# Performance work log

Measured on AMD Instinct MI355X. Metric: run time of the kernel, lower is better.

The kernel has to match this reference:

```python
"""One inference step of a hybrid decoder trunk (DEPTH layers) serving two request groups with shared weights.

Each layer: pre-RMSNorm -> single combined input projection whose columns are partitioned between
(A) an HGRN2 gated linear recurrence with state expansion (8 heads, 128x128 state per head) and
(B) an S5-style complex-diagonal state-space layer (64 channel groups of 16, 64-dim complex state each, GLU out);
the two head-group outputs are concatenated and sent through one output projection, plain residual add;
then pre-RMSNorm -> squared-ReLU MLP (hidden 4*D_MODEL) -> residual add. A final RMSNorm closes the trunk.

Inputs:
  x_prompt    (BATCH, SEQ, D_MODEL)          new sequences, positions 0..SEQ-1, zero initial state
  x_sample    (DEC_BATCH, DEC_SEQ, D_MODEL)  new tokens at positions PAST_LEN..PAST_LEN+DEC_SEQ-1
  state_hgrn  (DEPTH, DEC_BATCH, H_A, DK, DV)  HGRN2 recurrent matrix state per head
  state_s5_re (DEPTH, DEC_BATCH, G_B, P_STATE) real part of S5 complex state per channel group
  state_s5_im (DEPTH, DEC_BATCH, G_B, P_STATE) imaginary part
  followed by the weights.
Outputs (tuple):
  y_prompt          (BATCH, SEQ, D_MODEL)
  y_sample          (DEC_BATCH, DEC_SEQ, D_MODEL)
  new_hgrn_prompt   (DEPTH, BATCH, H_A, DK, DV)
  new_s5_re_prompt  (DEPTH, BATCH, G_B, P_STATE)
  new_s5_im_prompt  (DEPTH, BATCH, G_B, P_STATE)
  new_hgrn_sample   (DEPTH, DEC_BATCH, H_A, DK, DV)
  new_s5_re_sample  (DEPTH, DEC_BATCH, G_B, P_STATE)
  new_s5_im_sample  (DEPTH, DEC_BATCH, G_B, P_STATE)
"""
import math
import jax
import jax.numpy as jnp
from jax import lax

D_MODEL = 2048
BATCH = 4
SEQ = 2048
DEPTH = 1
DEC_BATCH = 128
DEC_SEQ = 4

MIX_WIDTH = D_MODEL
W_A = MIX_WIDTH // 2
W_B = MIX_WIDTH - W_A
HGRN_EXPAND = 128
H_A = W_A // HGRN_EXPAND
DK = HGRN_EXPAND
DV = W_A // H_A
CHUNK = 64
S5_GROUP = 16
G_B = W_B // S5_GROUP
P_STATE = 64
D_FF = 4 * D_MODEL
IN_COLS = 4 * W_A + W_B
EPS = 1e-6


def rmsnorm(x, g):
    xf = x.astype(jnp.float32)
    var = jnp.mean(xf * xf, axis=-1, keepdims=True)
    return xf * lax.rsqrt(var + EPS) * g.astype(jnp.float32)


def hgrn2_recurrence(q, k, v, logf, s0):
    """S_t = diag(f_t) S_{t-1} + k_t v_t^T, o_t = S_t^T q_t, evaluated chunk by chunk.
    q, k, logf: (B, T, H, DK); v: (B, T, H, DV); s0: (B, H, DK, DV)."""
    b, t = q.shape[0], q.shape[1]
    c = min(CHUNK, t)
    n = -(-t // c)
    pad = n * c - t
    if pad:
        padw = ((0, 0), (0, pad), (0, 0), (0, 0))
        q, k, v, logf = [jnp.pad(a, padw) for a in (q, k, v, logf)]

    def to_chunks(a):
        return jnp.moveaxis(a.reshape(b, n, c, a.shape[2], a.shape[3]), 1, 0)

    qc, kc, vc, gc = map(to_chunks, (q, k, v, logf))
    causal = jnp.tril(jnp.ones((c, c), dtype=bool))[None, :, :, None, None]

    def step(s, inp):
        qi, ki, vi, gi = inp
        bcum = jnp.cumsum(gi, axis=1)
        o_inter = jnp.einsum('bthk,bhkv->bthv', qi * jnp.exp(bcum), s)
        diff = bcum[:, :, None] - bcum[:, None, :]
        decay = jnp.exp(jnp.where(causal, diff, -jnp.inf))
        scores = jnp.einsum('bthk,bshk,btshk->bhts', qi, ki, decay)
        o_intra = jnp.einsum('bhts,bshv->bthv', scores, vi)
        b_last = bcum[:, -1]
        k_dec = ki * jnp.exp(b_last[:, None] - bcum)
        s_new = jnp.exp(b_last)[..., None] * s + jnp.einsum('bshk,bshv->bhkv', k_dec, vi)
        return s_new, o_inter + o_intra

    s_final, oc = lax.scan(step, s0, (qc, kc, vc, gc))
    o = jnp.moveaxis(oc, 0, 1).reshape(b, n * c, H_A, DV)[:, :t]
    return o, s_final


def hgrn2_mixer(q_pre, f_pre, i_pre, g_pre, lb, norm_g, s0):
    bsz, t, _ = q_pre.shape
    q = jax.nn.silu(q_pre)
    f = lb + (1.0 - lb) * jax.nn.sigmoid(f_pre)
    k = 1.0 - f
    logf = jnp.log(f)
    o, s_new = hgrn2_recurrence(q.reshape(bsz, t, H_A, DK), k.reshape(bsz, t, H_A, DK),
                                i_pre.reshape(bsz, t, H_A, DV), logf.reshape(bsz, t, H_A, DK), s0)
    o = rmsnorm(o.reshape(bsz, t, W_A), norm_g) * jax.nn.silu(g_pre)
    return o, s_new


def s5_mixer(u, a_re, a_im, b_re, b_im, c_re, c_im, d, log_step, glu_w, glu_b, x0_re, x0_im):
    """u: (B, T, W_B); x0_*: (B, G_B, P_STATE). Complex arithmetic on separate real / imaginary arrays."""
    bsz, t, _ = u.shape
    f32 = jnp.float32
    a_re = a_re.astype(f32)
    a_im = a_im.astype(f32)
    dt = jnp.exp(log_step.astype(f32))[:, None]
    mag = jnp.exp(a_re * dt)
    lam_re, lam_im = mag * jnp.cos(a_im * dt), mag * jnp.sin(a_im * dt)
    den = a_re * a_re + a_im * a_im
    nr, ni = lam_re - 1.0, lam_im
    r_re = (nr * a_re + ni * a_im) / den
    r_im = (ni * a_re - nr * a_im) / den
    b_re = b_re.astype(f32)
    b_im = b_im.astype(f32)
    bb_re = r_re[..., None] * b_re - r_im[..., None] * b_im
    bb_im = r_re[..., None] * b_im + r_im[..., None] * b_re
    ug = u.reshape(bsz, t, G_B, S5_GROUP)
    bu_re = jnp.einsum('btgc,gpc->btgp', ug, bb_re)
    bu_im = jnp.einsum('btgc,gpc->btgp', ug, bb_im)
    bu_re = bu_re.at[:, 0].add(lam_re * x0_re - lam_im * x0_im)
    bu_im = bu_im.at[:, 0].add(lam_re * x0_im + lam_im * x0_re)
    a_el_re = jnp.broadcast_to(lam_re, bu_re.shape)
    a_el_im = jnp.broadcast_to(lam_im, bu_im.shape)

    def combine(e1, e2):
        a1r, a1i, b1r, b1i = e1
        a2r, a2i, b2r, b2i = e2
        return (a2r * a1r - a2i * a1i, a2r * a1i + a2i * a1r,
                a2r * b1r - a2i * b1i + b2r, a2r * b1i + a2i * b1r + b2i)

    _, _, xr, xi = lax.associative_scan(combine, (a_el_re, a_el_im, bu_re, bu_im), axis=1)
    y = (jnp.einsum('btgp,gcp->btgc', xr, c_re.astype(f32))
         - jnp.einsum('btgp,gcp->btgc', xi, c_im.astype(f32)))
    y = y.reshape(bsz, t, W_B) + d.astype(f32) * u
    y = jax.nn.gelu(y)
    y = y * jax.nn.sigmoid(y @ glu_w.astype(f32) + glu_b.astype(f32))
    return y, xr[:, -1], xi[:, -1]


def trunk_layer(x, s_hgrn0, x0_re, x0_im, lb, w_in, w_out, norm1_g, norm2_g, hgrn_norm_g,
                s5_a_re, s5_a_im, s5_b_re, s5_b_im, s5_c_re, s5_c_im, s5_d, s5_log_step,
                glu_w, glu_b, mlp_up, mlp_down):
    h = rmsnorm(x, norm1_g)
    proj = h @ w_in.astype(jnp.float32)
    q_pre, f_pre, i_pre, g_pre, u = jnp.split(proj, [W_A, 2 * W_A, 3 * W_A, 4 * W_A], axis=-1)
    o_a, s_a = hgrn2_mixer(q_pre, f_pre, i_pre, g_pre, lb, hgrn_norm_g, s_hgrn0.astype(jnp.float32))
    o_b, xr, xi = s5_mixer(u, s5_a_re, s5_a_im, s5_b_re, s5_b_im, s5_c_re, s5_c_im, s5_d,
                           s5_log_step, glu_w, glu_b,
                           x0_re.astype(jnp.float32), x0_im.astype(jnp.float32))
    mix = jnp.concatenate([o_a, o_b], axis=-1) @ w_out.astype(jnp.float32)
    x = x + mix.astype(x.dtype)
    h2 = rmsnorm(x, norm2_g)
    ff = jnp.square(jax.nn.relu(h2 @ mlp_up.astype(jnp.float32))) @ mlp_down.astype(jnp.float32)
    x = x + ff.astype(x.dtype)
    return x, s_a, xr, xi


def setup_inputs(seed: int = 0) -> dict:
    key = jax.random.key(seed)
    ks = jax.random.split(key, 32)
    f32 = jnp.float32
    nrm = lambda k, shape, s: jax.random.normal(k, shape, f32) * s
    n_idx = jnp.arange(P_STATE, dtype=f32)
    return {
        "x_prompt": nrm(ks[0], (BATCH, SEQ, D_MODEL), 1.0),
        "x_sample": nrm(ks[1], (DEC_BATCH, DEC_SEQ, D_MODEL), 1.0),
        "state_hgrn": nrm(ks[2], (DEPTH, DEC_BATCH, H_A, DK, DV), 0.5),
        "state_s5_re": nrm(ks[3], (DEPTH, DEC_BATCH, G_B, P_STATE), 0.1),
        "state_s5_im": nrm(ks[4], (DEPTH, DEC_BATCH, G_B, P_STATE), 0.1),
        "w_in": nrm(ks[5], (DEPTH, D_MODEL, IN_COLS), D_MODEL ** -0.5),
        "w_out": nrm(ks[6], (DEPTH, MIX_WIDTH, D_MODEL), MIX_WIDTH ** -0.5),
        "norm1_g": 1.0 + nrm(ks[7], (DEPTH, D_MODEL), 0.01),
        "norm2_g": 1.0 + nrm(ks[8], (DEPTH, D_MODEL), 0.01),
        "hgrn_lb_logits": nrm(ks[9], (DEPTH + 1, W_A), 0.1),
        "hgrn_norm_g": 1.0 + nrm(ks[10], (DEPTH, W_A), 0.01),
        "s5_a_re": -0.5 + nrm(ks[11], (DEPTH, G_B, P_STATE), 0.01),
        "s5_a_im": math.pi * n_idx + nrm(ks[12], (DEPTH, G_B, P_STATE), 0.01),
        "s5_b_re": nrm(ks[13], (DEPTH, G_B, P_STATE, S5_GROUP), (2 * S5_GROUP) ** -0.5),
        "s5_b_im": nrm(ks[14], (DEPTH, G_B, P_STATE, S5_GROUP), (2 * S5_GROUP) ** -0.5),
        "s5_c_re": nrm(ks[15], (DEPTH, G_B, S5_GROUP, P_STATE), P_STATE ** -0.5),
        "s5_c_im": nrm(ks[16], (DEPTH, G_B, S5_GROUP, P_STATE), P_STATE ** -0.5),
        "s5_d": nrm(ks[17], (DEPTH, W_B), 1.0),
        "s5_log_step": jax.random.uniform(ks[18], (DEPTH, G_B), f32, math.log(0.001), math.log(0.1)),
        "glu_w": nrm(ks[19], (DEPTH, W_B, W_B), W_B ** -0.5),
        "glu_b": nrm(ks[20], (DEPTH, W_B), 0.01),
        "mlp_up": nrm(ks[21], (DEPTH, D_MODEL, D_FF), D_MODEL ** -0.5),
        "mlp_down": nrm(ks[22], (DEPTH, D_FF, D_MODEL), D_FF ** -0.5),
        "final_norm_g": 1.0 + nrm(ks[23], (D_MODEL,), 0.01),
    }


def reference(x_prompt, x_sample, state_hgrn, state_s5_re, state_s5_im, w_in, w_out, norm1_g, norm2_g,
              hgrn_lb_logits, hgrn_norm_g, s5_a_re, s5_a_im, s5_b_re, s5_b_im, s5_c_re, s5_c_im, s5_d,
              s5_log_step, glu_w, glu_b, mlp_up, mlp_down, final_norm_g):
    f32 = jnp.float32
    lb_all = jnp.cumsum(jax.nn.softmax(hgrn_lb_logits.astype(f32), axis=0), axis=0)
    bp = x_prompt.shape[0]
    xp, xs = x_prompt, x_sample
    hp_list, rp_list, ip_list, hs_list, rs_list, is_list = [], [], [], [], [], []
    for l in range(DEPTH):
        shared = (lb_all[l], w_in[l], w_out[l], norm1_g[l], norm2_g[l], hgrn_norm_g[l],
                  s5_a_re[l], s5_a_im[l], s5_b_re[l], s5_b_im[l], s5_c_re[l], s5_c_im[l], s5_d[l],
                  s5_log_step[l], glu_w[l], glu_b[l], mlp_up[l], mlp_down[l])
        xp, sh_p, sr_p, si_p = trunk_layer(
            xp, jnp.zeros((bp, H_A, DK, DV), f32), jnp.zeros((bp, G_B, P_STATE), f32),
            jnp.zeros((bp, G_B, P_STATE), f32), *shared)
        xs, sh_s, sr_s, si_s = trunk_layer(xs, state_hgrn[l], state_s5_re[l], state_s5_im[l], *shared)
        hp_list.append(sh_p); rp_list.append(sr_p); ip_list.append(si_p)
        hs_list.append(sh_s); rs_list.append(sr_s); is_list.append(si_s)
    y_prompt = rmsnorm(xp, final_norm_g).astype(x_prompt.dtype)
    y_sample = rmsnorm(xs, final_norm_g).astype(x_sample.dtype)
    new_hgrn_prompt = jnp.stack(hp_list)
    new_s5_re_prompt = jnp.stack(rp_list)
    new_s5_im_prompt = jnp.stack(ip_list)
    new_hgrn_sample = jnp.stack(hs_list)
    new_s5_re_sample = jnp.stack(rs_list)
    new_s5_im_sample = jnp.stack(is_list)
    return (y_prompt, y_sample, new_hgrn_prompt, new_s5_re_prompt, new_s5_im_prompt,
            new_hgrn_sample, new_s5_re_sample, new_s5_im_sample)
```

## Files before the change

### kernel.hip

```cpp
#include <hip/hip_runtime.h>
#include <hip/hip_cooperative_groups.h>
#include <cstdio>
#include <cstdint>
namespace cg = cooperative_groups;

#define LAS __attribute__((address_space(3)))
typedef unsigned short bf16_t;
typedef short bf16x8 __attribute__((ext_vector_type(8)));
typedef float f32x4 __attribute__((ext_vector_type(4)));
typedef float f32x2 __attribute__((ext_vector_type(2)));
typedef unsigned u32x4 __attribute__((ext_vector_type(4)));
typedef unsigned u32x2 __attribute__((ext_vector_type(2)));

__device__ __forceinline__ unsigned cvt_pk_bf16(float lo, float hi) { unsigned r; asm volatile("v_cvt_pk_bf16_f32 %0, %1, %2" : "=v"(r) : "v"(lo), "v"(hi)); return r; }
__device__ __forceinline__ float bf_lo(unsigned w) { return __uint_as_float(w << 16); }
__device__ __forceinline__ float bf_hi(unsigned w) { return __uint_as_float(w & 0xffff0000u); }
__device__ __forceinline__ float bf2f(bf16_t v) { return __uint_as_float(((unsigned)v) << 16); }
__device__ __forceinline__ bf16_t f2bf(float f) { return (bf16_t)(cvt_pk_bf16(f, 0.f) & 0xffffu); }
__device__ __forceinline__ float sigm_f(float v) { return __builtin_amdgcn_rcpf(1.f + __expf(-v)); }
__device__ __forceinline__ float silu_f(float v) { return v * __builtin_amdgcn_rcpf(1.f + __expf(-v)); }
__device__ __forceinline__ float gelu_tanh_f(float v) { const float u = 1.5957691216057308f * (v + 0.044715f * v * v * v); return v * __builtin_amdgcn_rcpf(1.f + __expf(-u)); }
__device__ __forceinline__ float wave_sum(float v) {
#pragma unroll
    for (int o = 1; o < 64; o <<= 1) v += __shfl_xor(v, o);
// ... 244 lines not shown
            for (int bj = 0; bj < 2; ++bj) { const int col = colt + bj * HALF; const f32x4 v0 = acc[ai][bj][m][0] + *(const f32x4*)(xr + col), v1 = acc[ai][bj][m][1] + *(const f32x4*)(xr + col + 4);
                *(f32x4*)(X1 + (size_t)row * DM + col) = v0; *(f32x4*)(X1 + (size_t)row * DM + col + 4) = v1;
                *(u32x4*)(A2 + (size_t)row * DM + col) = EPI_PK8(v0, v1);
                ss += (v0[0] * v0[0] + v0[1] * v0[1]) + (v0[2] * v0[2] + v0[3] * v0[3]) + (v1[0] * v1[0] + v1[1] * v1[1]) + (v1[2] * v1[2] + v1[3] * v1[3]); }
            ss += __shfl_xor(ss, 16); ss += __shfl_xor(ss, 32);
            if (fq == 0) atomicAdd(SS2 + row, ss); }
    }
};
struct EpiUp {
    static constexpr bool PERM = true, AFTER_DRAIN = false;
    const float* SS2; bf16_t* H;
    __device__ __forceinline__ void operator()(const f32x4 (&acc)[2][2][4][2], const Unit& u, int wr, int wc, int fr, int fq) const {
        const int colt = u.pn * BM + wc * 32 + 8 * fq;
        EPI_FOR_ROWS { const int row = EPI_ROW;
            const float rs = rsqrtf(SS2[row] * (1.f / DM) + 1e-6f);
#pragma unroll
            for (int bj = 0; bj < 2; ++bj) { f32x4 v0 = acc[ai][bj][m][0] * rs, v1 = acc[ai][bj][m][1] * rs;
#pragma unroll
                for (int j = 0; j < 4; ++j) { const float a = fmaxf(v0[j], 0.f), b = fmaxf(v1[j], 0.f); v0[j] = a * a; v1[j] = b * b; }
                *(u32x4*)(H + (size_t)row * DFF + colt + bj * HALF) = EPI_PK8(v0, v1); } }
    }
};
struct EpiDown {
    static constexpr bool PERM = true, AFTER_DRAIN = false;
    bf16_t* PART;
    __device__ __forceinline__ void operator()(const f32x4 (&acc)[2][2][4][2], const Unit& u, int wr, int wc, int fr, int fq) const {
        const int colt = u.pn * BM + wc * 32 + 8 * fq;
        EPI_FOR_ROWS { const int row = EPI_ROW;
#pragma unroll
            for (int bj = 0; bj < 2; ++bj) *(u32x4*)(PART + ((size_t)u.z * NTOK + row) * DM + colt + bj * HALF) = EPI_PK8(acc[ai][bj][m][0], acc[ai][bj][m][1]); }
    }
};
}
__device__ __forceinline__ void transpose_item(const float* W, int K, int N, bf16_t* WT, LAS float* scr, int item, int lane, const float* kscale) {
    const int nblk = N / 32, kb = item / nblk, nb = item % nblk, k0 = 64 * kb, n0 = 32 * nb;
#pragma unroll 8
    for (int i = 0; i < 32; ++i) { const int kk = 2 * i + (lane >> 5); float v = W[(size_t)(k0 + kk) * N + n0 + (lane & 31)]; if (kscale) v *= kscale[k0 + kk]; scr[kk * 33 + (lane & 31)] = v; }
    LDS_WAIT();
    const int c = lane & 7;
#pragma unroll
    for (int j = 0; j < 4; ++j) { const int n = (lane >> 3) + 8 * j; const LAS float* s = scr + (8 * c) * 33 + n;
        u32x4 o; o.x = cvt_pk_bf16(s[0 * 33], s[1 * 33]); o.y = cvt_pk_bf16(s[2 * 33], s[3 * 33]); o.z = cvt_pk_bf16(s[4 * 33], s[5 * 33]); o.w = cvt_pk_bf16(s[6 * 33], s[7 * 33]);
        *(u32x4*)(WT + (size_t)(n0 + n) * K + k0 + 8 * c) = o; }
    LDS_WAIT();
}
__device__ __forceinline__ void rms_row_bf16(const float* xrow, const float* g, bf16_t* orow, int lane) {
    const f32x4* xr = (const f32x4*)xrow + lane; f32x4 v[8]; float s = 0.f;
#pragma unroll
    for (int j = 0; j < 8; ++j) { v[j] = xr[64 * j]; s += (v[j][0] * v[j][0] + v[j][1] * v[j][1]) + (v[j][2] * v[j][2] + v[j][3] * v[j][3]); }
    const float rstd = rsqrtf(wave_sum(s) * (1.f / DM) + 1e-6f);
    const f32x4* gr = (const f32x4*)g + lane; u32x2* o8 = (u32x2*)orow + lane;
#pragma unroll
    for (int j = 0; j < 8; ++j) { const f32x4 gv = gr[64 * j]; o8[64 * j] = (u32x2){cvt_pk_bf16(v[j][0] * rstd * gv[0], v[j][1] * rstd * gv[1]), cvt_pk_bf16(v[j][2] * rstd * gv[2], v[j][3] * rstd * gv[3])}; }
}

__device__ __forceinline__ void s5_table_item(int g, int q, const float* a_re, const float* a_im, const float* b_re, const float* b_im, const float* c_re, const float* c_im, const float* dd, const float* log_step,
                                              bf16_t* TB, bf16_t* GT, float* LAMT, float* BBT, LAS float* L, int tid) {
    LAS float* LAMR = L; LAS float* LAMI = L + 2112; LAS float* BBR = L + 4224; LAS float* BBI = L + 5248; LAS float* CR = L + 6272; LAS float* CI = L + 7296; LAS float* KQ = L + 8320;
    const float dt = __expf(log_step[g]);
    for (int idx = tid; idx < 2112; idx += 512) { const int j = idx >> 6, p = idx & 63; const float are = a_re[g * 64 + p], aim = a_im[g * 64 + p];
        const float mag = __expf((float)j * are * dt); const float rev = (float)j * (aim * dt) * 0.15915494309189535f; const float fr = rev - rintf(rev);
        LAMR[idx] = mag * cosf(fr * 6.283185307179586f); LAMI[idx] = mag * sinf(fr * 6.283185307179586f); }
    for (int idx = tid; idx < 1024; idx += 512) { const int p = idx >> 4; const float are = a_re[g * 64 + p], aim = a_im[g * 64 + p];
        const float mag = __expf(are * dt); const float rev = (aim * dt) * 0.15915494309189535f; const float fr = rev - rintf(rev);
        const float lr = mag * cosf(fr * 6.283185307179586f), li = mag * sinf(fr * 6.283185307179586f);
        const float den = are * are + aim * aim, nr = lr - 1.f, ni = li, rr = (nr * are + ni * aim) / den, ri = (ni * are - nr * aim) / den;
        const float br = b_re[g * 1024 + idx], bi = b_im[g * 1024 + idx]; BBR[idx] = rr * br - ri * bi; BBI[idx] = rr * bi + ri * br;
        CR[idx] = c_re[g * 1024 + idx]; CI[idx] = c_im[g * 1024 + idx]; }
    __syncthreads();
    {
        const int cc = tid & 255, jh = tid >> 8, c = cc >> 4, c1 = cc & 15; float a4[4] = {0.f, 0.f, 0.f, 0.f};
        for (int p = 0; p < 64; ++p) { const float cr = CR[c * 64 + p], ci = CI[c * 64 + p], br = BBR[p * 16 + c1], bi = BBI[p * 16 + c1]; const float cbr = cr * br - ci * bi, cbi = cr * bi + ci * br;
#pragma unroll
            for (int e = 0; e < 4; ++e) { const int j = 8 * q + 4 * jh + e; a4[e] += LAMR[j * 64 + p] * cbr - LAMI[j * 64 + p] * cbi; } }
#pragma unroll
        for (int e = 0; e < 4; ++e) { const int j = 8 * q + 4 * jh + e; KQ[(4 * jh + e) * 256 + cc] = a4[e] + ((j == 0 && c == c1) ? dd[g * 16 + c] : 0.f); }
    }
    __syncthreads();
    bf16_t* TBg = TB + (size_t)g * 512 * 640;
    for (int idx = tid; idx < 4096; idx += 512) {
        const int jl = idx >> 9, t = (idx >> 4) & 31, c = idx & 15, j = 8 * q + jl;
        if (t >= j) { const LAS float* k = KQ + jl * 256 + c * 16; u32x4 w0, w1;
            w0.x = cvt_pk_bf16(k[0], k[1]); w0.y = cvt_pk_bf16(k[2], k[3]); w0.z = cvt_pk_bf16(k[4], k[5]); w0.w = cvt_pk_bf16(k[6], k[7]);
            w1.x = cvt_pk_bf16(k[8], k[9]); w1.y = cvt_pk_bf16(k[10], k[11]); w1.z = cvt_pk_bf16(k[12], k[13]); w1.w = cvt_pk_bf16(k[14], k[15]);
            u32x4* d = (u32x4*)(TBg + (size_t)(t * 16 + c) * 640 + (t - j) * 16); d[0] = w0; d[1] = w1; } }
    for (int idx = tid; idx < 4096; idx += 512) {
        const int tl = idx >> 9, c = (idx >> 5) & 15, s = idx & 31, t = 8 * q + tl;
        if (s > t) { u32x4* d = (u32x4*)(TBg + (size_t)(t * 16 + c) * 640 + s * 16); d[0] = (u32x4){0u, 0u, 0u, 0u}; d[1] = (u32x4){0u, 0u, 0u, 0u}; } }
    for (int idx = tid; idx < 16384; idx += 512) {
        const int p = idx & 63, ri = (idx >> 6) & 1, c = (idx >> 7) & 15, tl = idx >> 11, t = 8 * q + tl;
        const float lr = LAMR[(t + 1) * 64 + p], li = LAMI[(t + 1) * 64 + p], cr = CR[c * 64 + p], ci = CI[c * 64 + p];
        const float val = ri == 0 ? (cr * lr - ci * li) : -(cr * li + ci * lr);
        TBg[(size_t)(t * 16 + c) * 640 + 512 + ri * 64 + p] = f2bf(val); }
    bf16_t* GTg = GT + (size_t)g * 256 * 512;
    for (int idx = tid; idx < 16384; idx += 512) {
        const int sc = idx & 511, s = sc >> 4, c1 = sc & 15, r = 32 * q + (idx >> 9), ri = r >> 6, p = r & 63;
        const float lr = LAMR[(31 - s) * 64 + p], li = LAMI[(31 - s) * 64 + p], br = BBR[p * 16 + c1], bi = BBI[p * 16 + c1];
        GTg[(size_t)r * 512 + sc] = f2bf(ri == 0 ? (lr * br - li * bi) : (lr * bi + li * br)); }
    for (int idx = tid; idx < 2048; idx += 512) {
        ((u32x4*)(GTg + (size_t)(128 + 32 * q) * 512))[idx] = (u32x4){0u, 0u, 0u, 0u}; }
    if (q == 0) {
        if (tid < 64) { f32x4 v; v[0] = LAMR[64 + tid]; v[1] = LAMI[64 + tid]; v[2] = LAMR[32 * 64 + tid]; v[3] = LAMI[32 * 64 + tid]; *(f32x4*)(LAMT + (size_t)(g * 64 + tid) * 4) = v; }
        for (int idx = tid; idx < 1024; idx += 512) { *(f32x2*)(BBT + ((size_t)g * 1024 + idx) * 2) = (f32x2){BBR[idx], BBI[idx]}; }
    }
    __syncthreads();
}

__device__ __forceinline__ void hgrn_pre_item(int item, const float* LF, const bf16_t* QB, const bf16_t* VB, bf16_t* PRE, float* DL, LAS float* tot, int tid) {
    const int bh = item >> 5, c = item & 31, b = bh >> 3, h = bh & 7, seg = tid >> 7, k = tid & 127;
    const size_t base = (size_t)(b * 2048 + c * 64 + seg * 16) * WA + h * 128 + k;
    float lf[16], qv[16]; bf16_t vv[16];
#pragma unroll
    for (int i = 0; i < 16; ++i) { lf[i] = LF[base + (size_t)i * WA]; qv[i] = bf2f(QB[base + (size_t)i * WA]); vv[i] = VB[base + (size_t)i * WA]; }
    float pl[16]; float run = 0.f;
#pragma unroll
    for (int i = 0; i < 16; ++i) { run += lf[i]; pl[i] = run; }
    tot[seg * 128 + k] = run;
    __syncthreads();
    float off = 0.f, bl = 0.f;
#pragma unroll
    for (int s = 0; s < 4; ++s) { const float t = tot[s * 128 + k]; if (s < seg) off += t; bl += t; }
    __syncthreads();
    bf16_t* P = PRE + (size_t)item * 32768;
    float kh[16];
#pragma unroll
    for (int i = 0; i < 16; ++i) { const float bc = pl[i] + off, kk = 1.f - __expf(lf[i]);
        P[(seg * 16 + i) * 128 + k] = f2bf(qv[i] * __expf(bc)); P[8192 + (seg * 16 + i) * 128 + k] = f2bf(kk * __expf(-bc)); kh[i] = kk * __expf(bl - bc); }
    u32x4 w0, w1;
    w0.x = cvt_pk_bf16(kh[0], kh[1]); w0.y = cvt_pk_bf16(kh[2], kh[3]); w0.z = cvt_pk_bf16(kh[4], kh[5]); w0.w = cvt_pk_bf16(kh[6], kh[7]);
    w1.x = cvt_pk_bf16(kh[8], kh[9]); w1.y = cvt_pk_bf16(kh[10], kh[11]); w1.z = cvt_pk_bf16(kh[12], kh[13]); w1.w = cvt_pk_bf16(kh[14], kh[15]);
    { u32x4* d = (u32x4*)(P + 16384 + k * 64 + seg * 16); d[0] = w0; d[1] = w1; }
    w0.x = (unsigned)vv[0] | ((unsigned)vv[1] << 16); w0.y = (unsigned)vv[2] | ((unsigned)vv[3] << 16); w0.z = (unsigned)vv[4] | ((unsigned)vv[5] << 16); w0.w = (unsigned)vv[6] | ((unsigned)vv[7] << 16);
    w1.x = (unsigned)vv[8] | ((unsigned)vv[9] << 16); w1.y = (unsigned)vv[10] | ((unsigned)vv[11] << 16); w1.z = (unsigned)vv[12] | ((unsigned)vv[13] << 16); w1.w = (unsigned)vv[14] | ((unsigned)vv[15] << 16);
    { u32x4* d = (u32x4*)(P + 24576 + k * 64 + seg * 16); d[0] = w0; d[1] = w1; }
    if (seg == 0) DL[(size_t)item * 128 + k] = __expf(bl);
}

constexpr int CH_QT = 0, CH_KT = 17408, CH_KH = 34816, CH_VT = 53248, CH_P = 71680, CH_ST = 80896, CH_DL = 115712;
__device__ __forceinline__ bf16x8 ldfrag(const LAS unsigned char* base, int row, int stride, int kb) { return *(const LAS bf16x8*)(base + row * stride + kb); }
__device__ __forceinline__ void hgrn_chain(int b, int h, const bf16_t* PRE, const float* DL, float* ORAW, float* out_state, LAS unsigned char* lds, int tid) {
    const int lane = tid & 63, w = __builtin_amdgcn_readfirstlane(tid >> 6), l15 = lane & 15, lq = lane >> 4;
    f32x4 sacc[8];
#pragma unroll
    for (int i = 0; i < 8; ++i) sacc[i] = (f32x4){0.f, 0.f, 0.f, 0.f};
    for (int i = tid; i < 34816 / 16; i += 512) ((LAS u32x4*)(lds + CH_ST))[i] = (u32x4){0u, 0u, 0u, 0u};
    const int item0 = (b * 8 + h) * 32;
    u32x4 pf[8]; float dlv = 0.f;
    {   const u32x4* src = (const u32x4*)(PRE + (size_t)item0 * 32768);
#pragma unroll
        for (int j = 0; j < 8; ++j) pf[j] = src[tid + 512 * j];
        if (tid < 128) dlv = DL[(size_t)item0 * 128 + tid]; }
    for (int c = 0; c < 32; ++c) {
#pragma unroll
        for (int j = 0; j < 8; ++j) { const int pi = (tid + 512 * j) & 1023; int off;
            if (j < 2) off = CH_QT + (pi >> 4) * 272 + (pi & 15) * 16; else if (j < 4) off = CH_KT + (pi >> 4) * 272 + (pi & 15) * 16;
            else if (j < 6) off = CH_KH + (pi >> 3) * 144 + (pi & 7) * 16; else off = CH_VT + (pi >> 3) * 144 + (pi & 7) * 16;
            *(LAS u32x4*)(lds + off) = pf[j]; }
        if (tid < 128) ((LAS float*)(lds + CH_DL))[tid] = dlv;
        __syncthreads();
        if (c + 1 < 32) { const u32x4* src = (const u32x4*)(PRE + (size_t)(item0 + c + 1) * 32768);
// ... 9 lines not shown
#pragma unroll
            for (int j = 0; j < 4; ++j) a[j] = (s0 + j <= t) ? a[j] : 0.f;
            *(LAS u32x2*)(lds + CH_P + t * 144 + s0 * 2) = (u32x2){cvt_pk_bf16(a[0], a[1]), cvt_pk_bf16(a[2], a[3])}; } }
        __syncthreads();
        bf16x8 aV[2], aS[4];
#pragma unroll
        for (int ss = 0; ss < 2; ++ss) aV[ss] = ldfrag(lds + CH_VT, 16 * w + l15, 144, (ss * 32 + 8 * lq) * 2);
#pragma unroll
        for (int ks = 0; ks < 4; ++ks) aS[ks] = ldfrag(lds + CH_ST, 16 * w + l15, 272, (ks * 32 + 8 * lq) * 2);
        const int tok0 = b * 2048 + c * 64;
#pragma unroll
        for (int tt = 0; tt < 4; ++tt) { f32x4 a = (f32x4){0.f, 0.f, 0.f, 0.f};
#pragma unroll
            for (int ss = 0; ss < 2; ++ss) a = __builtin_amdgcn_mfma_f32_16x16x32_bf16(aV[ss], ldfrag(lds + CH_P, 16 * tt + l15, 144, (ss * 32 + 8 * lq) * 2), a, 0, 0, 0);
#pragma unroll
            for (int ks = 0; ks < 4; ++ks) a = __builtin_amdgcn_mfma_f32_16x16x32_bf16(aS[ks], ldfrag(lds + CH_QT, 16 * tt + l15, 272, (ks * 32 + 8 * lq) * 2), a, 0, 0, 0);
            *(f32x4*)(ORAW + (size_t)(tok0 + 16 * tt + l15) * WA + h * 128 + 16 * w + 4 * lq) = a; }
#pragma unroll
        for (int kt = 0; kt < 8; ++kt) { const f32x4 d4 = *(const LAS f32x4*)(lds + CH_DL + (16 * kt + 4 * lq) * 4); sacc[kt] = sacc[kt] * d4;
#pragma unroll
            for (int ss = 0; ss < 2; ++ss) sacc[kt] = __builtin_amdgcn_mfma_f32_16x16x32_bf16(ldfrag(lds + CH_KH, 16 * kt + l15, 144, (ss * 32 + 8 * lq) * 2), aV[ss], sacc[kt], 0, 0, 0); }
        __syncthreads();
#pragma unroll
        for (int kt = 0; kt < 8; ++kt) *(LAS u32x2*)(lds + CH_ST + (16 * w + l15) * 272 + (16 * kt + 4 * lq) * 2) = (u32x2){cvt_pk_bf16(sacc[kt][0], sacc[kt][1]), cvt_pk_bf16(sacc[kt][2], sacc[kt][3])};
    }
    if (out_state) {
#pragma unroll
    for (int kt = 0; kt < 8; ++kt)
#pragma unroll
        for (int j = 0; j < 4; ++j) out_state[((size_t)(b * 8 + h) * 128 + 16 * kt + 4 * lq + j) * 128 + 16 * w + l15] = sacc[kt][j]; }
    __syncthreads();
}

__device__ __forceinline__ void hgrn_sample_item(int bh, const float* LF, const bf16_t* QB, const bf16_t* VB, const float* s0, float* ORAWS, float* out_state, LAS float* red, int tid) {
    const int b = bh >> 3, h = bh & 7, v4 = tid & 31, kr = tid >> 5;
    f32x4 S[8];
#pragma unroll
    for (int i = 0; i < 8; ++i) S[i] = *(const f32x4*)(s0 + ((size_t)bh * 128 + kr + 16 * i) * 128 + 4 * v4);
#pragma unroll
    for (int t = 0; t < 4; ++t) {
        const size_t rb = (size_t)(NPROMPT + b * 4 + t) * WA + h * 128;
        const u32x2 vw = *(const u32x2*)(VB + rb + 4 * v4); const f32x4 vv = (f32x4){bf_lo(vw.x), bf_hi(vw.x), bf_lo(vw.y), bf_hi(vw.y)};
        f32x4 po = (f32x4){0.f, 0.f, 0.f, 0.f};
#pragma unroll
        for (int i = 0; i < 8; ++i) { const int k = kr + 16 * i; const float f = __expf(LF[rb + k]), kk = 1.f - f, q = bf2f(QB[rb + k]);
            S[i] = S[i] * f + vv * kk; po += S[i] * q; }
        *(LAS f32x4*)(red + kr * 128 + 4 * v4) = po;
        __syncthreads();
        if (tid < 128) { float s = 0.f;
#pragma unroll
            for (int j = 0; j < 16; ++j) s += red[j * 128 + tid];
            ORAWS[(size_t)(b * 4 + t) * WA + h * 128 + tid] = s; }
        __syncthreads();
    }
    if (out_state) {
#pragma unroll
    for (int i = 0; i < 8; ++i) *(f32x4*)(out_state + ((size_t)bh * 128 + kr + 16 * i) * 128 + 4 * v4) = S[i]; }
}

__device__ __forceinline__ void s5_scan(int g, const float* XLOC, const float* LAMT, bf16_t* UG, float* o_rp, float* o_ip, int tid) {
    if (tid < 256) { const int b = tid >> 6, p = tid & 63; const f32x4 lm = *(const f32x4*)(LAMT + (size_t)(g * 64 + p) * 4); const float l32r = lm[2], l32i = lm[3];
        float cr = 0.f, ci = 0.f;
        for (int cb = 0; cb < 4; ++cb) { float xr[16], xi[16];
#pragma unroll
            for (int i = 0; i < 16; ++i) { const size_t row = (size_t)g * 256 + b * 64 + cb * 16 + i; xr[i] = XLOC[row * 128 + p]; xi[i] = XLOC[row * 128 + 64 + p]; }
#pragma unroll
            for (int i = 0; i < 16; ++i) { const size_t row = (size_t)g * 256 + b * 64 + cb * 16 + i;
                UG[row * 640 + 512 + p] = f2bf(cr); UG[row * 640 + 576 + p] = f2bf(ci);
                const float nr = l32r * cr - l32i * ci + xr[i], ni = l32r * ci + l32i * cr + xi[i]; cr = nr; ci = ni; } }
        if (o_rp) o_rp[(size_t)(b * 64 + g) * 64 + p] = cr; if (o_ip) o_ip[(size_t)(b * 64 + g) * 64 + p] = ci; }
    __threadfence();
    __syncthreads();
}

__device__ __forceinline__ void s5_sample_item(int item, const bf16_t* US, const float* LAMT, const float* BBT, const float* c_re, const float* c_im, const float* dd, const float* x0r, const float* x0i,
                                               bf16_t* YBUF, float* o_rs, float* o_is, LAS float* L, int tid) {
    const int g = item >> 4, b = (item & 15) * 8 + (tid >> 6), lane = tid & 63, wv = tid >> 6;
    LAS float* CRs = L; LAS float* CIs = L + 16 * 65; LAS float* XS = L + 2 * 16 * 65 + wv * 512;
    for (int idx = tid; idx < 1024; idx += 512) { const int c = idx >> 6, p = idx & 63; CRs[c * 65 + p] = c_re[g * 1024 + idx]; CIs[c * 65 + p] = c_im[g * 1024 + idx]; }
    const f32x4 lm = *(const f32x4*)(LAMT + (size_t)(g * 64 + lane) * 4);
    float xr = x0r[(size_t)(b * 64 + g) * 64 + lane], xi = x0i[(size_t)(b * 64 + g) * 64 + lane];
    float bbr[16], bbi[16];
#pragma unroll
    for (int c = 0; c < 16; c += 2) { const f32x4 v = *(const f32x4*)(BBT + ((size_t)(g * 64 + lane) * 16 + c) * 2); bbr[c] = v[0]; bbi[c] = v[1]; bbr[c + 1] = v[2]; bbi[c + 1] = v[3]; }
    float myu = 0.f;
#pragma unroll
    for (int t = 0; t < 4; ++t) {
        const u32x4* up = (const u32x4*)(US + (size_t)(b * 4 + t) * WA + g * 16); const u32x4 u0 = up[0], u1 = up[1];
        const float u[16] = {bf_lo(u0.x), bf_hi(u0.x), bf_lo(u0.y), bf_hi(u0.y), bf_lo(u0.z), bf_hi(u0.z), bf_lo(u0.w), bf_hi(u0.w), bf_lo(u1.x), bf_hi(u1.x), bf_lo(u1.y), bf_hi(u1.y), bf_lo(u1.z), bf_hi(u1.z), bf_lo(u1.w), bf_hi(u1.w)};
        float br = 0.f, bi = 0.f;
// ... 31 lines not shown
        s += (v[j][0] * v[j][0] + v[j][1] * v[j][1]) + (v[j][2] * v[j][2] + v[j][3] * v[j][3]); }
    const float rstd = rsqrtf(wave_sum(s) * (1.f / DM) + 1e-6f);
#pragma unroll
    for (int j = 0; j < 8; ++j) { const f32x4 gv = ((const f32x4*)gf)[lane + 64 * j]; xr[lane + 64 * j] = (f32x4){v[j][0] * rstd * gv[0], v[j][1] * rstd * gv[1], v[j][2] * rstd * gv[2], v[j][3] * rstd * gv[3]}; }
}
constexpr int LDS_BYTES = 147456, NPH = 9;
struct Args { const float* in[24]; float* out; unsigned char* ws; int ph_lo, ph_hi, coop, omask; };

__global__ void __launch_bounds__(512, 2) mk(Args a) {
    extern __shared__ __attribute__((aligned(16))) unsigned char lds_raw[];
    LAS unsigned char* lds = (LAS unsigned char*)lds_raw;
    cg::grid_group grid = cg::this_grid();
    const int tid = threadIdx.x, lane = tid & 63, wave = __builtin_amdgcn_readfirstlane(tid >> 6), G = gridDim.x, blk = blockIdx.x;
    const int gw = blk * 8 + wave, NGW = G * 8;
    unsigned char* ws = a.ws; float* out = a.out;
    const float *x_p = a.in[0], *x_s = a.in[1];
    bf16_t* UG = (bf16_t*)(ws + WS_UG); float* XLOC = (float*)(ws + WS_XLOC); bf16_t* US = (bf16_t*)(ws + WS_US); bf16_t* WTDOWN = (bf16_t*)(ws + WS_WTDOWN);
    bf16_t* HB = (bf16_t*)(ws + WS_HB); bf16_t* YBUF = (bf16_t*)(ws + WS_YBUF); bf16_t* QB = (bf16_t*)(ws + WS_QB); bf16_t* VB = (bf16_t*)(ws + WS_VB); bf16_t* GB = (bf16_t*)(ws + WS_GB);
    float* LF = (float*)(ws + WS_LF); float* ORAW = LF; bf16_t* WTGLU = (bf16_t*)(ws + WS_WTGLU); bf16_t* WTOUT = (bf16_t*)(ws + WS_WTOUT); bf16_t* HH = (bf16_t*)(ws + WS_H);
    bf16_t* WTIN = (bf16_t*)(ws + WS_WTIN); bf16_t* PRE = (bf16_t*)(ws + WS_PRE); bf16_t* WTUP = (bf16_t*)(ws + WS_WTUP); bf16_t* A2 = (bf16_t*)(ws + WS_A2); bf16_t* TB = (bf16_t*)(ws + WS_TB);
    bf16_t* MIX = (bf16_t*)(ws + WS_MIX); bf16_t* GT = (bf16_t*)(ws + WS_GT); bf16_t* PART = (bf16_t*)(ws + WS_PART);
    float* SS2 = (float*)(ws + WS_SS2); float* LB = (float*)(ws + WS_LB); float* LAMT = (float*)(ws + WS_LAMT); float* BBT = (float*)(ws + WS_BBT); float* DL = (float*)(ws + WS_DL); float* ORAWS = (float*)(ws + WS_ORAWS);
    float* X1 = out + O_YP;
    float* o_hp = (a.omask & 4) ? out + O_HP : nullptr; float* o_rp = (a.omask & 8) ? out + O_RP : nullptr; float* o_ip = (a.omask & 16) ? out + O_IP : nullptr;
    float* o_hs = (a.omask & 32) ? out + O_HS : nullptr; float* o_rs = (a.omask & 64) ? out + O_RS : nullptr; float* o_is = (a.omask & 128) ? out + O_IS : nullptr;
    const int lo = a.ph_lo, hi = a.ph_hi;
#define IN(k) (lo <= (k) && (k) < hi)
#define SEAM(k) do { if (IN(k) && IN((k) + 1) && a.coop) grid.sync(); } while (0)

    if (IN(0)) {
        for (int it = blk; it < 256; it += G) s5_table_item(it >> 2, it & 3, a.in[11], a.in[12], a.in[13], a.in[14], a.in[15], a.in[16], a.in[17], a.in[18], TB, GT, LAMT, BBT, (LAS float*)lds, tid);
        for (int i = blk * 512 + tid; i < NTOK; i += G * 512) SS2[i] = 0.f;
        for (int i = blk * 512 + tid; i < WA; i += G * 512) { const float e0 = __expf(a.in[9][i]), e1 = __expf(a.in[9][WA + i]); LB[i] = e0 / (e0 + e1); }
        LAS float* scr = (LAS float*)(lds + wave * 16384);
        constexpr int I_IN = (DM / 64) * (INC / 32), I_GLU = (WA / 64) * (WA / 32), I_OUT = (DM / 64) * (DM / 32);
        for (int it = gw; it < I_IN + I_GLU + I_OUT; it += NGW) {
            if (it < I_IN) transpose_item(a.in[5], DM, INC, WTIN, scr, it, lane, nullptr);
            else if (it < I_IN + I_GLU) transpose_item(a.in[19], WA, WA, WTGLU, scr, it - I_IN, lane, nullptr);
            else transpose_item(a.in[6], DM, DM, WTOUT, scr, it - I_IN - I_GLU, lane, nullptr);
        }
        for (int r = gw; r < NTOK; r += NGW) rms_row_bf16(r < NPROMPT ? x_p + (size_t)r * DM : x_s + (size_t)(r - NPROMPT) * DM, a.in[7], HB + (size_t)r * DM, lane);
        __syncthreads();
    }
    SEAM(0);
    if (IN(1)) {
        pg8::Gemm g{HB, WTIN, DM, DM, DM}; pg8::TileOrder S; S.init(NTOK, INC, 1, G, blk);
        pg8::Epi1 E{ws, LB};
        pg8::gemm_phase<pg8::Epi1, pg8::TileOrder, true, true>(lds, g, S, E);
    }
    SEAM(1);
    if (IN(2)) {
        { pg8::Gemm g{UG, GT, 512, 640, 512}; pg8::GroupOrder S{0, 64, 1, G, blk, (size_t)256 * 640, (size_t)256 * 512}; pg8::EpiS1 E{XLOC};
          pg8::gemm_phase<pg8::EpiS1, pg8::GroupOrder, true, true>(lds, g, S, E); }
        __syncthreads();
        const int nfree = G > 64 ? G - 64 : G, fb = G > 64 ? blk - 64 : blk;
        if (fb >= 0) for (int it = fb; it < 1024; it += nfree) hgrn_pre_item(it, LF, QB, VB, PRE, DL, (LAS float*)lds, tid);
        __syncthreads();
    }
    SEAM(2);
    if (IN(3)) {
        if (blk < 32) { hgrn_chain(blk >> 3, blk & 7, PRE, DL, ORAW, o_hp, lds, tid); }
        else if (blk < 96) { const int g = blk - 32; s5_scan(g, XLOC, LAMT, UG, o_rp, o_ip, tid);
            pg8::Gemm gm{UG, TB, 640, 640, 640}; pg8::GroupOrder S{g, 1, 2, 1, 0, (size_t)256 * 640, (size_t)512 * 640}; pg8::EpiS2 E{YBUF};
            pg8::gemm_phase<pg8::EpiS2, pg8::GroupOrder, true, true>(lds, gm, S, E); }
        else { const int r = blk - 96, nr = G - 96;
            for (int it = r; it < 1024; it += nr) hgrn_sample_item(it, LF, QB, VB, a.in[2], ORAWS, o_hs, (LAS float*)lds, tid);
            __syncthreads();
            for (int it = r; it < 1024; it += nr) s5_sample_item(it, US, LAMT, BBT, a.in[15], a.in[16], a.in[17], a.in[3], a.in[4], YBUF, o_rs, o_is, (LAS float*)lds, tid); }
        __syncthreads();
    }
    SEAM(3);
    if (IN(4)) {
        { pg8::Gemm g{YBUF, WTGLU, WA, WA, WA}; pg8::TileOrder S; S.init(NTOK, WA, 1, G, blk); pg8::EpiGlu E{YBUF, a.in[20], MIX};
          pg8::gemm_phase<pg8::EpiGlu, pg8::TileOrder, true, true>(lds, g, S, E); }
        __syncthreads();
        const int ngemm = G >= 136 ? 136 : G, nfreew = (G - ngemm) * 8, nslot = nfreew * 2 + ngemm * 8;
        constexpr int I_UP = (DM / 64) * (DFF / 32), I_DN = (DFF / 64) * (DM / 32), I_ALL = I_UP + I_DN + NTOK;
        LAS float* scr = (LAS float*)(lds + wave * 16384);
        const int nmine = blk >= ngemm ? 2 : 1;
        for (int sl = 0; sl < nmine; ++sl) { const int slot = blk >= ngemm ? ((blk - ngemm) * 8 + wave) * 2 + sl : nfreew * 2 + blk * 8 + wave;
            for (int it = slot; it < I_ALL; it += nslot) {
                if (it < I_UP) transpose_item(a.in[21], DM, DFF, WTUP, scr, it, lane, a.in[8]);
                else if (it < I_UP + I_DN) transpose_item(a.in[22], DFF, DM, WTDOWN, scr, it - I_UP, lane, nullptr);
                else gate_row(it - I_UP - I_DN, ORAW, ORAWS, GB, a.in[10], MIX, lane);
            } }
        __syncthreads();
    }
    SEAM(4);
    if (IN(5)) {
        pg8::Gemm g{MIX, WTOUT, DM, DM, DM}; pg8::TileOrder S; S.init(NTOK, DM, 1, G, blk); pg8::EpiOut E{x_p, x_s, X1, A2, SS2};
        pg8::gemm_phase<pg8::EpiOut, pg8::TileOrder, true, true>(lds, g, S, E);
    }
    SEAM(5);
    if (IN(6)) {
        pg8::Gemm g{A2, WTUP, DM, DM, DM}; pg8::TileOrder S; S.init(NTOK, DFF, 1, G, blk); pg8::EpiUp E{SS2, HH};
        pg8::gemm_phase<pg8::EpiUp, pg8::TileOrder, true, true>(lds, g, S, E);
    }
    SEAM(6);
    if (IN(7)) {
        pg8::Gemm g{HH, WTDOWN, DM, DFF, DFF}; pg8::TileOrder S; S.init(NTOK, DM, 4, G, blk); pg8::EpiDown E{PART};
        pg8::gemm_phase<pg8::EpiDown, pg8::TileOrder, true, true>(lds, g, S, E);
    }
    SEAM(7);
    if (IN(8)) { for (int r = gw; r < NTOK; r += NGW) final_row(r, X1, PART, a.in[23], lane); }
#undef IN
#undef SEAM
}

static int mk_grid = 0;
static void mk_setup() {
    if (mk_grid) return;
    int dev = 0, cus = 0, per_cu = 0;
    (void)hipGetDevice(&dev); (void)hipDeviceGetAttribute(&cus, hipDeviceAttributeMultiprocessorCount, dev);
    (void)hipFuncSetAttribute((const void*)mk, hipFuncAttributeMaxDynamicSharedMemorySize, LDS_BYTES);
    (void)hipOccupancyMaxActiveBlocksPerMultiprocessor(&per_cu, (const void*)mk, 512, LDS_BYTES);
    (void)hipGetLastError();
    mk_grid = cus > 0 ? cus : 256;
    fprintf(stderr, "mk_setup: cus %d per_cu %d grid %d\n", cus, per_cu, mk_grid);
}
static void mk_launch(void* const* d_in, void* d_out, void* d_ws, hipStream_t stream, int lo, int hi, int coop, int omask) {
    mk_setup();
    Args a{};
    for (int i = 0; i < 24; ++i) a.in[i] = (const float*)d_in[i];
    a.out = (float*)d_out; a.ws = (unsigned char*)d_ws; a.ph_lo = lo; a.ph_hi = hi; a.coop = coop; a.omask = omask;
    void* args[] = {&a};
    hipError_t e;
    if (coop) e = hipLaunchCooperativeKernel((const void*)mk, dim3(mk_grid), dim3(512), args, LDS_BYTES, stream);
    else { hipLaunchKernelGGL(mk, dim3(mk_grid), dim3(512), LDS_BYTES, stream, a); e = hipPeekAtLastError(); }
    if (e != hipSuccess) fprintf(stderr, "mk launch failed: %s (grid %d, phases %d..%d)\n", hipGetErrorString(e), mk_grid, lo, hi);
}
extern "C" void kernel_launch(void* const* d_in, const int* in_sizes, int n_in, void* d_out, int out_size, void* d_ws, size_t ws_size, hipStream_t stream) {
    if (ws_size < WS_END || n_in < 24) { fprintf(stderr, "kernel_launch: ws %zu < %zu or n_in %d < 24; nothing launched\n", ws_size, (size_t)WS_END, n_in); return; }
    mk_launch(d_in, d_out, d_ws, stream, 0, NPH, 1, 0xFF);
}
```

Before: 1.436 ms.

## Widen weight transposes, prefetch HGRN prep, batch decode reductions, move MLP transposes

The weight-transpose helper now handles 64x64 tiles using vectorized f32x4 loads and a wider LDS scratch. The HGRN2 chunk-prep loop is split into load and compute steps, so the next item's loads are issued while the current one is computed. The decode HGRN step stages gates, q and v in LDS and does a single reduction after all four tokens instead of syncing per token. The MLP weight transposes move out of the GLU phase and run after the output-projection GEMM, leaving only gate rows in the GLU phase; this changes the cross-phase work split and raises register pressure.

```diff
diff --git a/kernel.hip b/kernel.hip
--- a/kernel.hip
+++ b/kernel.hip
@@ -300,15 +300,19 @@
     }
 };
 }
+constexpr int TR_WAVE_LDS = 64 * 65 * 4;
 __device__ __forceinline__ void transpose_item(const float* W, int K, int N, bf16_t* WT, LAS float* scr, int item, int lane, const float* kscale) {
-    const int nblk = N / 32, kb = item / nblk, nb = item % nblk, k0 = 64 * kb, n0 = 32 * nb;
-#pragma unroll 8
-    for (int i = 0; i < 32; ++i) { const int kk = 2 * i + (lane >> 5); float v = W[(size_t)(k0 + kk) * N + n0 + (lane & 31)]; if (kscale) v *= kscale[k0 + kk]; scr[kk * 33 + (lane & 31)] = v; }
+    const int nblk = N / 64, kb = item / nblk, nb = item % nblk, k0 = 64 * kb, n0 = 64 * nb, kr = lane >> 4, n4 = (lane & 15) * 4;
+    f32x4 v[16];
+#pragma unroll
+    for (int i = 0; i < 16; ++i) v[i] = *(const f32x4*)(W + (size_t)(k0 + 4 * i + kr) * N + n0 + n4);
+#pragma unroll
+    for (int i = 0; i < 16; ++i) { const int k = 4 * i + kr; f32x4 x = v[i]; if (kscale) x = x * kscale[k0 + k]; LAS float* d = scr + k * 65 + n4; d[0] = x[0]; d[1] = x[1]; d[2] = x[2]; d[3] = x[3]; }
     LDS_WAIT();
     const int c = lane & 7;
 #pragma unroll
-    for (int j = 0; j < 4; ++j) { const int n = (lane >> 3) + 8 * j; const LAS float* s = scr + (8 * c) * 33 + n;
-        u32x4 o; o.x = cvt_pk_bf16(s[0 * 33], s[1 * 33]); o.y = cvt_pk_bf16(s[2 * 33], s[3 * 33]); o.z = cvt_pk_bf16(s[4 * 33], s[5 * 33]); o.w = cvt_pk_bf16(s[6 * 33], s[7 * 33]);
+    for (int j = 0; j < 8; ++j) { const int n = (lane >> 3) + 8 * j; const LAS float* s = scr + (8 * c) * 65 + n;
+        u32x4 o; o.x = cvt_pk_bf16(s[0 * 65], s[1 * 65]); o.y = cvt_pk_bf16(s[2 * 65], s[3 * 65]); o.z = cvt_pk_bf16(s[4 * 65], s[5 * 65]); o.w = cvt_pk_bf16(s[6 * 65], s[7 * 65]);
         *(u32x4*)(WT + (size_t)(n0 + n) * K + k0 + 8 * c) = o; }
     LDS_WAIT();
 }
@@ -374,12 +378,14 @@
     __syncthreads();
 }
 
-__device__ __forceinline__ void hgrn_pre_item(int item, const float* LF, const bf16_t* QB, const bf16_t* VB, bf16_t* PRE, float* DL, LAS float* tot, int tid) {
+__device__ __forceinline__ void hgrn_pre_load(int item, const float* LF, const bf16_t* QB, const bf16_t* VB, float (&lf)[16], bf16_t (&qv)[16], bf16_t (&vv)[16], int tid) {
     const int bh = item >> 5, c = item & 31, b = bh >> 3, h = bh & 7, seg = tid >> 7, k = tid & 127;
     const size_t base = (size_t)(b * 2048 + c * 64 + seg * 16) * WA + h * 128 + k;
-    float lf[16], qv[16]; bf16_t vv[16];
-#pragma unroll
-    for (int i = 0; i < 16; ++i) { lf[i] = LF[base + (size_t)i * WA]; qv[i] = bf2f(QB[base + (size_t)i * WA]); vv[i] = VB[base + (size_t)i * WA]; }
+#pragma unroll
+    for (int i = 0; i < 16; ++i) { lf[i] = LF[base + (size_t)i * WA]; qv[i] = QB[base + (size_t)i * WA]; vv[i] = VB[base + (size_t)i * WA]; }
+}
+__device__ __forceinline__ void hgrn_pre_compute(int item, const float (&lf)[16], const bf16_t (&qv)[16], const bf16_t (&vv)[16], bf16_t* PRE, float* DL, LAS float* tot, int tid) {
+    const int seg = tid >> 7, k = tid & 127;
     float pl[16]; float run = 0.f;
 #pragma unroll
     for (int i = 0; i < 16; ++i) { run += lf[i]; pl[i] = run; }
@@ -393,7 +399,7 @@
     float kh[16];
 #pragma unroll
     for (int i = 0; i < 16; ++i) { const float bc = pl[i] + off, kk = 1.f - __expf(lf[i]);
-        P[(seg * 16 + i) * 128 + k] = f2bf(qv[i] * __expf(bc)); P[8192 + (seg * 16 + i) * 128 + k] = f2bf(kk * __expf(-bc)); kh[i] = kk * __expf(bl - bc); }
+        P[(seg * 16 + i) * 128 + k] = f2bf(bf2f(qv[i]) * __expf(bc)); P[8192 + (seg * 16 + i) * 128 + k] = f2bf(kk * __expf(-bc)); kh[i] = kk * __expf(bl - bc); }
     u32x4 w0, w1;
     w0.x = cvt_pk_bf16(kh[0], kh[1]); w0.y = cvt_pk_bf16(kh[2], kh[3]); w0.z = cvt_pk_bf16(kh[4], kh[5]); w0.w = cvt_pk_bf16(kh[6], kh[7]);
     w1.x = cvt_pk_bf16(kh[8], kh[9]); w1.y = cvt_pk_bf16(kh[10], kh[11]); w1.z = cvt_pk_bf16(kh[12], kh[13]); w1.w = cvt_pk_bf16(kh[14], kh[15]);
@@ -469,30 +475,31 @@
     __syncthreads();
 }
 
-__device__ __forceinline__ void hgrn_sample_item(int bh, const float* LF, const bf16_t* QB, const bf16_t* VB, const float* s0, float* ORAWS, float* out_state, LAS float* red, int tid) {
+__device__ __forceinline__ void hgrn_sample_item(int bh, const float* LF, const bf16_t* QB, const bf16_t* VB, const float* s0, float* ORAWS, float* out_state, LAS float* L, int tid) {
     const int b = bh >> 3, h = bh & 7, v4 = tid & 31, kr = tid >> 5;
+    { const int t = tid >> 7, k = tid & 127; const size_t rb = (size_t)(NPROMPT + b * 4 + t) * WA + h * 128 + k;
+      const float f = __expf(LF[rb]); L[(t * 3 + 0) * 128 + k] = f; L[(t * 3 + 1) * 128 + k] = 1.f - f; L[(t * 3 + 2) * 128 + k] = bf2f(QB[rb]); L[1536 + t * 128 + k] = bf2f(VB[rb]); }
     f32x4 S[8];
 #pragma unroll
     for (int i = 0; i < 8; ++i) S[i] = *(const f32x4*)(s0 + ((size_t)bh * 128 + kr + 16 * i) * 128 + 4 * v4);
+    __syncthreads();
 #pragma unroll
     for (int t = 0; t < 4; ++t) {
-        const size_t rb = (size_t)(NPROMPT + b * 4 + t) * WA + h * 128;
-        const u32x2 vw = *(const u32x2*)(VB + rb + 4 * v4); const f32x4 vv = (f32x4){bf_lo(vw.x), bf_hi(vw.x), bf_lo(vw.y), bf_hi(vw.y)};
-        f32x4 po = (f32x4){0.f, 0.f, 0.f, 0.f};
-#pragma unroll
-        for (int i = 0; i < 8; ++i) { const int k = kr + 16 * i; const float f = __expf(LF[rb + k]), kk = 1.f - f, q = bf2f(QB[rb + k]);
+        const f32x4 vv = *(const LAS f32x4*)(L + 1536 + t * 128 + 4 * v4); f32x4 po = (f32x4){0.f, 0.f, 0.f, 0.f};
+#pragma unroll
+        for (int i = 0; i < 8; ++i) { const int k = kr + 16 * i; const float f = L[(t * 3 + 0) * 128 + k], kk = L[(t * 3 + 1) * 128 + k], q = L[(t * 3 + 2) * 128 + k];
             S[i] = S[i] * f + vv * kk; po += S[i] * q; }
-        *(LAS f32x4*)(red + kr * 128 + 4 * v4) = po;
-        __syncthreads();
-        if (tid < 128) { float s = 0.f;
-#pragma unroll
-            for (int j = 0; j < 16; ++j) s += red[j * 128 + tid];
-            ORAWS[(size_t)(b * 4 + t) * WA + h * 128 + tid] = s; }
-        __syncthreads();
-    }
+        *(LAS f32x4*)(L + 2048 + (t * 16 + kr) * 128 + 4 * v4) = po;
+    }
+    __syncthreads();
+    { const int t = tid >> 7, v = tid & 127; float s = 0.f;
+#pragma unroll
+      for (int j = 0; j < 16; ++j) s += L[2048 + (t * 16 + j) * 128 + v];
+      ORAWS[(size_t)(b * 4 + t) * WA + h * 128 + v] = s; }
     if (out_state) {
 #pragma unroll
     for (int i = 0; i < 8; ++i) *(f32x4*)(out_state + ((size_t)bh * 128 + kr + 16 * i) * 128 + 4 * v4) = S[i]; }
+    __syncthreads();
 }
 
 __device__ __forceinline__ void s5_scan(int g, const float* XLOC, const float* LAMT, bf16_t* UG, float* o_rp, float* o_ip, int tid) {
@@ -590,8 +597,8 @@
         for (int it = blk; it < 256; it += G) s5_table_item(it >> 2, it & 3, a.in[11], a.in[12], a.in[13], a.in[14], a.in[15], a.in[16], a.in[17], a.in[18], TB, GT, LAMT, BBT, (LAS float*)lds, tid);
         for (int i = blk * 512 + tid; i < NTOK; i += G * 512) SS2[i] = 0.f;
         for (int i = blk * 512 + tid; i < WA; i += G * 512) { const float e0 = __expf(a.in[9][i]), e1 = __expf(a.in[9][WA + i]); LB[i] = e0 / (e0 + e1); }
-        LAS float* scr = (LAS float*)(lds + wave * 16384);
-        constexpr int I_IN = (DM / 64) * (INC / 32), I_GLU = (WA / 64) * (WA / 32), I_OUT = (DM / 64) * (DM / 32);
+        LAS float* scr = (LAS float*)(lds + wave * TR_WAVE_LDS);
+        constexpr int I_IN = (DM / 64) * (INC / 64), I_GLU = (WA / 64) * (WA / 64), I_OUT = (DM / 64) * (DM / 64);
         for (int it = gw; it < I_IN + I_GLU + I_OUT; it += NGW) {
             if (it < I_IN) transpose_item(a.in[5], DM, INC, WTIN, scr, it, lane, nullptr);
             else if (it < I_IN + I_GLU) transpose_item(a.in[19], WA, WA, WTGLU, scr, it - I_IN, lane, nullptr);
@@ -611,8 +618,18 @@
         { pg8::Gemm g{UG, GT, 512, 640, 512}; pg8::GroupOrder S{0, 64, 1, G, blk, (size_t)256 * 640, (size_t)256 * 512}; pg8::EpiS1 E{XLOC};
           pg8::gemm_phase<pg8::EpiS1, pg8::GroupOrder, true, true>(lds, g, S, E); }
         __syncthreads();
-        const int nfree = G > 64 ? G - 64 : G, fb = G > 64 ? blk - 64 : blk;
-        if (fb >= 0) for (int it = fb; it < 1024; it += nfree) hgrn_pre_item(it, LF, QB, VB, PRE, DL, (LAS float*)lds, tid);
+        {
+            int it, step, last;
+            if (G == 256) { if (blk >= 64) { it = blk - 64; step = 192; last = 960; } else { it = 960 + blk; step = 1024; last = 1024; } } else { it = blk; step = G; last = 1024; }
+            float lfA[16], lfB[16]; bf16_t qA[16], qB[16], vA[16], vB[16];
+            if (it < last) hgrn_pre_load(it, LF, QB, VB, lfA, qA, vA, tid);
+            while (it < last) { const int nx = it + step;
+                if (nx < last) hgrn_pre_load(nx, LF, QB, VB, lfB, qB, vB, tid);
+                hgrn_pre_compute(it, lfA, qA, vA, PRE, DL, (LAS float*)lds, tid);
+#pragma unroll
+                for (int i = 0; i < 16; ++i) { lfA[i] = lfB[i]; qA[i] = qB[i]; vA[i] = vB[i]; }
+                it = nx; }
+        }
         __syncthreads();
     }
     SEAM(2);
@@ -632,22 +649,22 @@
         { pg8::Gemm g{YBUF, WTGLU, WA, WA, WA}; pg8::TileOrder S; S.init(NTOK, WA, 1, G, blk); pg8::EpiGlu E{YBUF, a.in[20], MIX};
           pg8::gemm_phase<pg8::EpiGlu, pg8::TileOrder, true, true>(lds, g, S, E); }
         __syncthreads();
-        const int ngemm = G >= 136 ? 136 : G, nfreew = (G - ngemm) * 8, nslot = nfreew * 2 + ngemm * 8;
-        constexpr int I_UP = (DM / 64) * (DFF / 32), I_DN = (DFF / 64) * (DM / 32), I_ALL = I_UP + I_DN + NTOK;
-        LAS float* scr = (LAS float*)(lds + wave * 16384);
-        const int nmine = blk >= ngemm ? 2 : 1;
-        for (int sl = 0; sl < nmine; ++sl) { const int slot = blk >= ngemm ? ((blk - ngemm) * 8 + wave) * 2 + sl : nfreew * 2 + blk * 8 + wave;
-            for (int it = slot; it < I_ALL; it += nslot) {
-                if (it < I_UP) transpose_item(a.in[21], DM, DFF, WTUP, scr, it, lane, a.in[8]);
-                else if (it < I_UP + I_DN) transpose_item(a.in[22], DFF, DM, WTDOWN, scr, it - I_UP, lane, nullptr);
-                else gate_row(it - I_UP - I_DN, ORAW, ORAWS, GB, a.in[10], MIX, lane);
-            } }
+        if (G > 136) { if (blk >= 136) for (int r = (blk - 136) * 8 + wave; r < NTOK; r += (G - 136) * 8) gate_row(r, ORAW, ORAWS, GB, a.in[10], MIX, lane); }
+        else for (int r = gw; r < NTOK; r += NGW) gate_row(r, ORAW, ORAWS, GB, a.in[10], MIX, lane);
         __syncthreads();
     }
     SEAM(4);
     if (IN(5)) {
         pg8::Gemm g{MIX, WTOUT, DM, DM, DM}; pg8::TileOrder S; S.init(NTOK, DM, 1, G, blk); pg8::EpiOut E{x_p, x_s, X1, A2, SS2};
         pg8::gemm_phase<pg8::EpiOut, pg8::TileOrder, true, true>(lds, g, S, E);
+        __syncthreads();
+        constexpr int I_UP = (DM / 64) * (DFF / 64), I_DN = (DFF / 64) * (DM / 64);
+        LAS float* scr = (LAS float*)(lds + wave * TR_WAVE_LDS);
+        const int nb2 = G > 16 ? 16 : 0, w0 = (blk - nb2) * 8 + wave, nw = (G - nb2) * 8;
+        if (blk >= nb2) for (int it = w0; it < I_UP + I_DN; it += nw) {
+            if (it < I_UP) transpose_item(a.in[21], DM, DFF, WTUP, scr, it, lane, a.in[8]);
+            else transpose_item(a.in[22], DFF, DM, WTDOWN, scr, it - I_UP, lane, nullptr); }
+        __syncthreads();
     }
     SEAM(5);
     if (IN(6)) {
@@ -689,5 +706,8 @@
 }
 extern "C" void kernel_launch(void* const* d_in, const int* in_sizes, int n_in, void* d_out, int out_size, void* d_ws, size_t ws_size, hipStream_t stream) {
     if (ws_size < WS_END || n_in < 24) { fprintf(stderr, "kernel_launch: ws %zu < %zu or n_in %d < 24; nothing launched\n", ws_size, (size_t)WS_END, n_in); return; }
+#ifdef PROBE_MASK
+    for (int k = 0; k < NPH; ++k) if ((PROBE_MASK >> k) & 1) mk_launch(d_in, d_out, d_ws, stream, k, k + 1, 0, 0);
+#endif
     mk_launch(d_in, d_out, d_ws, stream, 0, NPH, 1, 0xFF);
 }
```

After: 1.327 ms. 1.08x faster.
